# Kernel tuning notes

Measured on AMD Instinct MI355X. Metric: run time of the kernel, lower is better.

## Reference

```python
import jax
import jax.numpy as jnp
from jax import lax
import numpy as np

D_MODEL = 1024
BATCH = 4
SEQ = 4096
DEPTH = 4

SSM_WIDTH = D_MODEL // 2
SSM_GROUP = 16
SSM_GROUPS = SSM_WIDTH // SSM_GROUP
SSM_STATE = 64
DT_MIN = 1e-3
DT_MAX = 1e-1
CONV_CH = D_MODEL // 2
CONV_K = 3
HEAD_DIM = 64
N_HEADS = (D_MODEL // 2) // HEAD_DIM
N_KV_HEADS = 2
GQA = N_HEADS // N_KV_HEADS
ATTN_WIDTH = N_HEADS * HEAD_DIM
KV_WIDTH = N_KV_HEADS * HEAD_DIM
CMP_BLOCK = 32
SEL_BLOCK = 64
N_SELECT = 16
WINDOW = 512
CMP_HIDDEN = 256
Q_CHUNK = 64
FORCE_SCORE = 1e4
NSA_BRANCHES = 3
MIX_BRANCHES = 3
D_FF = -(-8 * D_MODEL // (3 * 256)) * 256
RMS_EPS = 1e-6
IN_WIDTH = SSM_WIDTH + 3 * CONV_CH + ATTN_WIDTH + 6 * KV_WIDTH + N_HEADS * NSA_BRANCHES + MIX_BRANCHES * D_MODEL


def rms_norm(x, g):
    xf = x.astype(jnp.float32)
    y = xf * lax.rsqrt(jnp.mean(xf * xf, axis=-1, keepdims=True) + RMS_EPS)
    return (y * g.astype(jnp.float32)).astype(x.dtype)


def masked_softmax(s, mask):
    s = jnp.where(mask, s, -jnp.inf)
    m = jnp.max(s, axis=-1, keepdims=True)
    m = jnp.where(jnp.isfinite(m), m, 0.0)
    e = jnp.exp(s - m)
    return e / jnp.maximum(jnp.sum(e, axis=-1, keepdims=True), 1e-30)


def split_projection(z):
    sizes = ([SSM_WIDTH, CONV_CH, CONV_CH, CONV_CH, ATTN_WIDTH] + [KV_WIDTH] * 6
             + [N_HEADS * NSA_BRANCHES, MIX_BRANCHES * D_MODEL])
    return jnp.split(z, np.cumsum(sizes)[:-1].tolist(), axis=-1)


def s5_mixer(u, lam_re, lam_im, b_re, b_im, c_re, c_im, d_skip, log_dt, w_glu):
    bsz, seq, _ = u.shape
    f32 = jnp.float32
    uf = u.astype(f32).reshape(bsz, seq, SSM_GROUPS, SSM_GROUP)
    lam = lax.complex(lam_re.astype(f32), lam_im.astype(f32))
    dt = jnp.exp(log_dt.astype(f32))[:, None]
    lam_bar = jnp.exp(lam * dt)
    b = lax.complex(b_re.astype(f32), b_im.astype(f32))
    b_bar = ((lam_bar - 1.0) / lam)[..., None] * b
    c = lax.complex(c_re.astype(f32), c_im.astype(f32))
    bu = jnp.einsum('bsgh,gph->bsgp', uf.astype(jnp.complex64), b_bar)
    a = jnp.broadcast_to(lam_bar, bu.shape)

    def combine(left, right):
        a_l, b_l = left
        a_r, b_r = right
        return a_r * a_l, a_r * b_l + b_r

    _, states = lax.associative_scan(combine, (a, bu), axis=1)
    y = jnp.einsum('bsgp,ghp->bsgh', states, c).real + d_skip.astype(f32).reshape(SSM_GROUPS, SSM_GROUP) * uf
    y = jax.nn.gelu(y.reshape(bsz, seq, SSM_WIDTH)).astype(u.dtype)
    y_lin, y_gate = jnp.split(y @ w_glu, 2, axis=-1)
    return y_lin * jax.nn.sigmoid(y_gate)


def short_conv_mixer(xin, gate_b, gate_c, conv_w, w_out):
    z = gate_c * xin
    z = lax.conv_general_dilated(z, conv_w[:, None, :], window_strides=(1,), padding=[(CONV_K - 1, 0)],
                                 dimension_numbers=('NWC', 'WIO', 'NWC'), feature_group_count=CONV_CH)
    return (gate_b * z) @ w_out


def nsa_mixer(q, k_cmp, v_cmp, k_sel, v_sel, k_win, v_win, gate_logits,
              q_norm_g, k_norm_g, cmp_pe, cmp_w1, cmp_w2, w_o):
    bsz, seq, _ = q.shape
    f32 = jnp.float32
    scale = HEAD_DIM ** -0.5
    pos = jnp.arange(seq)

    def heads(t, n):
        return t.reshape(bsz, seq, n, HEAD_DIM)

    q = rms_norm(heads(q, N_HEADS), q_norm_g).reshape(bsz, seq, N_KV_HEADS, GQA, HEAD_DIM)

    n_cmp = seq // CMP_BLOCK

    def compress(t, which):
        blocks = heads(t, N_KV_HEADS).reshape(bsz, n_cmp, CMP_BLOCK, N_KV_HEADS, HEAD_DIM) + cmp_pe[which][:, None, :]
        blocks = blocks.transpose(0, 1, 3, 2, 4).reshape(bsz, n_cmp, N_KV_HEADS, CMP_BLOCK * HEAD_DIM)
        return jax.nn.gelu(blocks @ cmp_w1[which]) @ cmp_w2[which]

    kc = rms_norm(compress(k_cmp, 0), k_norm_g[0])
    vc = compress(v_cmp, 1)
    s = jnp.einsum('bqhgd,bchd->bhgqc', q, kc).astype(f32) * scale
    cmp_end = (jnp.arange(n_cmp) + 1) * CMP_BLOCK - 1
    p_cmp = masked_softmax(s, cmp_end[None, :] <= pos[:, None])
    o_cmp = jnp.einsum('bhgqc,bchd->bqhgd', p_cmp.astype(vc.dtype), vc)

    n_blocks = seq // SEL_BLOCK
    n_top = min(N_SELECT, n_blocks)
    imp = jnp.sum(p_cmp, axis=2).reshape(bsz, N_KV_HEADS, seq, n_blocks, SEL_BLOCK // CMP_BLOCK).sum(-1)
    blk = jnp.arange(n_blocks)[None, :]
    cur = (pos // SEL_BLOCK)[:, None]
    forced = (blk == 0) | (blk == cur) | (blk == cur - 1)
    visible = blk * SEL_BLOCK <= pos[:, None]
    imp = jnp.where(forced, FORCE_SCORE, jnp.where(visible, imp, -jnp.inf))
    _, sel_idx = lax.top_k(imp, n_top)

    ks_blocks = rms_norm(heads(k_sel, N_KV_HEADS), k_norm_g[1]).reshape(
        bsz, n_blocks, SEL_BLOCK, N_KV_HEADS, HEAD_DIM).transpose(0, 3, 1, 2, 4)
    vs_blocks = heads(v_sel, N_KV_HEADS).reshape(
        bsz, n_blocks, SEL_BLOCK, N_KV_HEADS, HEAD_DIM).transpose(0, 3, 1, 2, 4)
    pad = ((0, 0), (WINDOW, 0), (0, 0), (0, 0))
    kw_pad = jnp.pad(rms_norm(heads(k_win, N_KV_HEADS), k_norm_g[2]), pad)
    vw_pad = jnp.pad(heads(v_win, N_KV_HEADS), pad)
    b_ix = jnp.arange(bsz)[:, None, None, None]
    h_ix = jnp.arange(N_KV_HEADS)[None, :, None, None]
    n_sel_keys = n_top * SEL_BLOCK

    def query_chunk(c):
        start = c * Q_CHUNK
        t = start + jnp.arange(Q_CHUNK)
        qc = lax.dynamic_slice_in_dim(q, start, Q_CHUNK, axis=1)
        idx = lax.dynamic_slice_in_dim(sel_idx, start, Q_CHUNK, axis=2)
        kg = ks_blocks[b_ix, h_ix, idx].reshape(bsz, N_KV_HEADS, Q_CHUNK, n_sel_keys, HEAD_DIM)
        vg = vs_blocks[b_ix, h_ix, idx].reshape(bsz, N_KV_HEADS, Q_CHUNK, n_sel_keys, HEAD_DIM)
        key_pos = (idx[..., None] * SEL_BLOCK + jnp.arange(SEL_BLOCK)).reshape(bsz, N_KV_HEADS, Q_CHUNK, n_sel_keys)
        s_sel = jnp.einsum('bqhgd,bhqkd->bhgqk', qc, kg).astype(f32) * scale
        p_sel = masked_softmax(s_sel, (key_pos <= t[:, None])[:, :, None])
        o_sel = jnp.einsum('bhgqk,bhqkd->bqhgd', p_sel.astype(vg.dtype), vg)
        kwc = lax.dynamic_slice_in_dim(kw_pad, start, Q_CHUNK + WINDOW, axis=1)
        vwc = lax.dynamic_slice_in_dim(vw_pad, start, Q_CHUNK + WINDOW, axis=1)
        wpos = (start - WINDOW + jnp.arange(Q_CHUNK + WINDOW))[None, :]
        wmask = (wpos <= t[:, None]) & (wpos > t[:, None] - WINDOW) & (wpos >= 0)
        s_win = jnp.einsum('bqhgd,bkhd->bhgqk', qc, kwc).astype(f32) * scale
        p_win = masked_softmax(s_win, wmask)
        o_win = jnp.einsum('bhgqk,bkhd->bqhgd', p_win.astype(vwc.dtype), vwc)
        return o_sel, o_win

    o_sel, o_win = lax.map(query_chunk, jnp.arange(seq // Q_CHUNK))

    def unchunk(o):
        return jnp.moveaxis(o, 0, 1).reshape(bsz, seq, N_KV_HEADS, GQA, HEAD_DIM)

    g = jax.nn.sigmoid(gate_logits.astype(f32)).reshape(bsz, seq, N_KV_HEADS, GQA, NSA_BRANCHES).astype(q.dtype)
    o = g[..., 0:1] * o_cmp + g[..., 1:2] * unchunk(o_sel) + g[..., 2:3] * unchunk(o_win)
    return o.reshape(bsz, seq, ATTN_WIDTH) @ w_o


def setup_inputs(seed: int = 0) -> dict:
    key = jax.random.key(seed)
    ks = jax.random.split(key, 24)
    f32 = jnp.float32
    nl, G, P, H = DEPTH, SSM_GROUPS, SSM_STATE, SSM_GROUP

    def nrm(k, shape, scale):
        return scale * jax.random.normal(k, shape, f32)

    return {
        'x': nrm(ks[0], (BATCH, SEQ, D_MODEL), 1.0),
        'mix_norm_g': 1.0 + nrm(ks[1], (nl, D_MODEL), 0.02),
        'w_in': nrm(ks[2], (nl, D_MODEL, IN_WIDTH), D_MODEL ** -0.5),
        'ssm_lam_re': -0.5 + nrm(ks[3], (nl, G, P), 0.01),
        'ssm_lam_im': jnp.pi * jnp.arange(P, dtype=f32) + nrm(ks[4], (nl, G, P), 0.01),
        'ssm_b_re': nrm(ks[5], (nl, G, P, H), (2 * H) ** -0.5),
        'ssm_b_im': nrm(ks[6], (nl, G, P, H), (2 * H) ** -0.5),
        'ssm_c_re': nrm(ks[7], (nl, G, H, P), 0.5 ** 0.5),
        'ssm_c_im': nrm(ks[8], (nl, G, H, P), 0.5 ** 0.5),
        'ssm_d': nrm(ks[9], (nl, SSM_WIDTH), 1.0),
        'ssm_log_dt': jax.random.uniform(ks[10], (nl, G), f32, float(np.log(DT_MIN)), float(np.log(DT_MAX))),
        'ssm_w_glu': nrm(ks[11], (nl, SSM_WIDTH, 2 * D_MODEL), SSM_WIDTH ** -0.5),
        'conv_w': nrm(ks[12], (nl, CONV_K, CONV_CH), CONV_K ** -0.5),
        'conv_w_out': nrm(ks[13], (nl, CONV_CH, D_MODEL), CONV_CH ** -0.5),
        'q_norm_g': 1.0 + nrm(ks[14], (nl, HEAD_DIM), 0.02),
        'k_norm_g': 1.0 + nrm(ks[15], (nl, NSA_BRANCHES, HEAD_DIM), 0.02),
        'cmp_pe': nrm(ks[16], (nl, 2, CMP_BLOCK, HEAD_DIM), 0.1),
        'cmp_w1': nrm(ks[17], (nl, 2, CMP_BLOCK * HEAD_DIM, CMP_HIDDEN), (CMP_BLOCK * HEAD_DIM) ** -0.5),
        'cmp_w2': nrm(ks[18], (nl, 2, CMP_HIDDEN, HEAD_DIM), CMP_HIDDEN ** -0.5),
        'nsa_w_o': nrm(ks[19], (nl, ATTN_WIDTH, D_MODEL), ATTN_WIDTH ** -0.5),
        'w_out': nrm(ks[20], (nl, D_MODEL, D_MODEL), D_MODEL ** -0.5),
        'ffn_norm_g': 1.0 + nrm(ks[21], (nl, D_MODEL), 0.02),
        'ffn_w_gate_up': nrm(ks[22], (nl, D_MODEL, 2 * D_FF), D_MODEL ** -0.5),
        'ffn_w_down': nrm(ks[23], (nl, D_FF, D_MODEL), D_FF ** -0.5),
    }


def reference(x, mix_norm_g, w_in, ssm_lam_re, ssm_lam_im, ssm_b_re, ssm_b_im, ssm_c_re, ssm_c_im,
              ssm_d, ssm_log_dt, ssm_w_glu, conv_w, conv_w_out, q_norm_g, k_norm_g, cmp_pe, cmp_w1,
              cmp_w2, nsa_w_o, w_out, ffn_norm_g, ffn_w_gate_up, ffn_w_down):
    bsz, seq, _ = x.shape
    for i in range(DEPTH):
        h = rms_norm(x, mix_norm_g[i])
        (u, c_b, c_c, c_x, q, k_c, v_c, k_s, v_s, k_w, v_w, nsa_gates, mix_gates) = split_projection(h @ w_in[i])
        y_ssm = s5_mixer(u, ssm_lam_re[i], ssm_lam_im[i], ssm_b_re[i], ssm_b_im[i], ssm_c_re[i], ssm_c_im[i],
                         ssm_d[i], ssm_log_dt[i], ssm_w_glu[i])
        y_conv = short_conv_mixer(c_x, c_b, c_c, conv_w[i], conv_w_out[i])
        y_attn = nsa_mixer(q, k_c, v_c, k_s, v_s, k_w, v_w, nsa_gates, q_norm_g[i], k_norm_g[i],
                           cmp_pe[i], cmp_w1[i], cmp_w2[i], nsa_w_o[i])
        gates = jax.nn.sigmoid(mix_gates.astype(jnp.float32)).astype(x.dtype).reshape(bsz, seq, MIX_BRANCHES, D_MODEL)
        mixed = gates[:, :, 0] * y_ssm + gates[:, :, 1] * y_conv + gates[:, :, 2] * y_attn
        x = x + mixed @ w_out[i]
        h = rms_norm(x, ffn_norm_g[i])
        f_gate, f_up = jnp.split(h @ ffn_w_gate_up[i], 2, axis=-1)
        x = x + (jax.nn.silu(f_gate) * f_up) @ ffn_w_down[i]
    return x
```

## Files before the change

### kernel.hip

```cpp
#include <hip/hip_runtime.h>
#include <hip/hip_cooperative_groups.h>
#include <stdint.h>
#include <cstdio>
#include <cstring>
namespace cg = cooperative_groups;

#ifndef MEGA
#define MEGA 1
#endif

typedef unsigned short bf16_t;
typedef short bf16x8 __attribute__((ext_vector_type(8)));
typedef float f32x4 __attribute__((ext_vector_type(4)));

#define T_TOK 16384
#define SEQL 4096
#define DM 1024
#define ZLD 6528
#define NIN 6424
#define DFF 2816
#define DEPTH 4
#define LDH 1088
#define LD5 576
#define LDA 2880
// ... 175 lines not shown
      _Pragma("unroll") for (int m = 0; m < 4; ++m) \
        _Pragma("unroll") for (int n = 0; n < 4; ++n) acc[m][n] = __builtin_amdgcn_mfma_f32_16x16x32_bf16(bfr[n], af[m], acc[m][n], 0, 0, 0); } } while (0)
  GLOAD0(ap, bp);
  GLOAD1(ap + kstepA, bp + 64);
  LSTORE0(smem + st_off);
  __syncthreads();
#pragma nounroll
  for (int kt = 0; kt < nk; kt += 2) {
    { const int t2 = (kt + 2 < nk) ? kt + 2 : nk - 1; const bf16_t* ap2 = ap + t2 * kstepA; const bf16_t* bp2 = bp + t2 * 64; GLOAD0(ap2, bp2); }
    __builtin_amdgcn_sched_barrier(0);
    COMPUTE(0);
    LSTORE1(smem + 32768 + st_off);
    __syncthreads();
    { const int t3 = (kt + 3 < nk) ? kt + 3 : nk - 1; const bf16_t* ap2 = ap + t3 * kstepA; const bf16_t* bp2 = bp + t3 * 64; GLOAD1(ap2, bp2); }
    __builtin_amdgcn_sched_barrier(0);
    COMPUTE(32768);
    LSTORE0(smem + st_off);
    __syncthreads();
  }
#undef GLOAD0
#undef GLOAD1
#undef LSTORE0
#undef LSTORE1
#undef COMPUTE
#undef GLQ
#undef LSQ
#undef GLREP
#undef LSREP
}

__device__ __forceinline__ void gemm_main_shallow(const bf16_t* __restrict__ A, int lda, const bf16_t* __restrict__ Bt, int ldb, int K, f32x4 (&acc)[4][4], char* smem) {
  const int tid = TIDX, lane = tid & 63, wave = tid >> 6, wr = wave >> 1, wc = wave & 1, l15 = lane & 15, q4 = lane >> 4;
  const int lrow = tid >> 3, lch = tid & 7;
  const bf16_t* ap = A + (size_t)lrow * lda + lch * 8;
  const bf16_t* bp = Bt + (size_t)lrow * ldb + lch * 8;
  const size_t sa = (size_t)32 * lda, sb = (size_t)32 * ldb;
  uint4 ra0, ra1, ra2, ra3, rb0, rb1, rb2, rb3;
  int nk = K >> 6;
  asm volatile("" : "+s"(nk));
  const int st_off = lds_off(lrow, lch);
  const int sw = (l15 >> 1) & 7;
  const int fr0 = l15 * 128 + (((q4 ^ (sw & 3)) << 4) | ((sw >> 2) << 6));
  const int a_off = wr * 8192 + fr0, b_off = 16384 + wc * 8192 + fr0;
#define GLOAD(AP, BP) do { ra0 = *(const uint4*)(AP); ra1 = *(const uint4*)((AP) + sa); ra2 = *(const uint4*)((AP) + 2 * sa); ra3 = *(const uint4*)((AP) + 3 * sa); \
                           rb0 = *(const uint4*)(BP); rb1 = *(const uint4*)((BP) + sb); rb2 = *(const uint4*)((BP) + 2 * sb); rb3 = *(const uint4*)((BP) + 3 * sb); } while (0)
#define LSTORE(PS) do { *(uint4*)(PS) = ra0; *(uint4*)((PS) + 4096) = ra1; *(uint4*)((PS) + 8192) = ra2; *(uint4*)((PS) + 12288) = ra3; \
                        *(uint4*)((PS) + 16384) = rb0; *(uint4*)((PS) + 20480) = rb1; *(uint4*)((PS) + 24576) = rb2; *(uint4*)((PS) + 28672) = rb3; } while (0)
  GLOAD(ap, bp);
  LSTORE(smem + st_off);
  __syncthreads();
#pragma nounroll
  for (int kt = 0; kt < nk; ++kt) {
    const int bo = (kt & 1) * 32768;
    const bool more = kt + 1 < nk;
    if (more) { const bf16_t* ap2 = ap + (kt + 1) * 64; const bf16_t* bp2 = bp + (kt + 1) * 64; GLOAD(ap2, bp2); }
#pragma unroll
    for (int ks = 0; ks < 2; ++ks) {
      bf16x8 af[4], bfr[4];
      const char* pa = smem + bo + (a_off ^ (ks * 64));
      const char* pb = smem + bo + (b_off ^ (ks * 64));
#pragma unroll
      for (int m = 0; m < 4; ++m) af[m] = *(const bf16x8*)(pa + m * 2048);
#pragma unroll
      for (int n = 0; n < 4; ++n) bfr[n] = *(const bf16x8*)(pb + n * 2048);
#pragma unroll
      for (int m = 0; m < 4; ++m)
#pragma unroll
        for (int n = 0; n < 4; ++n) acc[m][n] = __builtin_amdgcn_mfma_f32_16x16x32_bf16(bfr[n], af[m], acc[m][n], 0, 0, 0);
    }
    if (more) { char* ps = smem + (bo ^ 32768) + st_off; LSTORE(ps); }
    __syncthreads();
  }
#undef GLOAD
#undef LSTORE
}

__device__ __forceinline__ void zero_acc(f32x4 (&acc)[4][4]) {
#pragma unroll
  for (int m = 0; m < 4; ++m)
#pragma unroll
    for (int n = 0; n < 4; ++n) acc[m][n] = (f32x4){0.f, 0.f, 0.f, 0.f};
}
__device__ __forceinline__ bool tile_coords(int u, int nN, int& tm, int& tn) {
  const int xcd = u & 7, loc = u >> 3;
  const int sb = loc >> 6, mi = loc & 7, ni = (loc >> 3) & 7;
  tm = xcd * 16 + (sb & 1) * 8 + mi; tn = (sb >> 1) * 8 + ni;
  return tn < nN;
}
__device__ __forceinline__ int tile_slots(int nN) { return 128 * ((nN + 7) & ~7); }
#define EPI_SETUP const int lane_ = TIDX & 63, wave_ = TIDX >> 6; const int rbase = tm * 128 + (wave_ >> 1) * 64 + (lane_ & 15); const int cbase = tn * 128 + (wave_ & 1) * 64 + (lane_ >> 4) * 4;

__device__ void phase_gemm_in(const Params& P, char* smem) {
  for (int u = BIDX; u < tile_slots(51); u += gridDim.x) {
    int tm, tn; if (!tile_coords(u, 51, tm, tn)) continue;
    f32x4 acc[4][4]; zero_acc(acc);
    gemm_main(P.hbuf + (size_t)tm * 128 * LDH, LDH, P.Wt_in + (size_t)tn * 128 * LDH, LDH, DM, acc, smem);
    EPI_SETUP
    const bool is_gate = (tn >= ZC_MIX / 128) && (tn < ZC_NG / 128);
#pragma unroll
    for (int m = 0; m < 4; ++m)
#pragma unroll
      for (int n = 0; n < 4; ++n) {
        const int row = rbase + m * 16, col = cbase + n * 16;
        f32x4 v = acc[m][n];
        if (is_gate) { v[0] = sigmoidf_(v[0]); v[1] = sigmoidf_(v[1]); v[2] = sigmoidf_(v[2]); v[3] = sigmoidf_(v[3]); }
        uint2 w; w.x = pack2(v[0], v[1]); w.y = pack2(v[2], v[3]);
        *(uint2*)(smem + (row - tm * 128) * 272 + (col - tn * 128) * 2) = w;
      }
    __syncthreads();
    {
      const int tid = TIDX;
#pragma unroll
      for (int i = 0; i < 8; ++i) {
        const int id = tid + 256 * i, r = id >> 4, c16 = id & 15;
        const uint4 v = *(const uint4*)(smem + r * 272 + c16 * 16);
        *(uint4*)(P.z + (size_t)(tm * 128 + r) * ZLD + tn * 128 + c16 * 8) = v;
      }
    }
    __syncthreads();
  }
}
__device__ void phase_gemm_resid(const Params& P, const bf16_t* A, int lda, const bf16_t* Bt, int K, char* smem, float alpha = 1.0f) {
  for (int u = BIDX; u < tile_slots(8); u += gridDim.x) {
    int tm, tn; if (!tile_coords(u, 8, tm, tn)) continue;
    f32x4 acc[4][4]; zero_acc(acc);
    gemm_main(A + (size_t)tm * 128 * lda, lda, Bt + (size_t)tn * 128 * (K + 64), K + 64, K, acc, smem);
    EPI_SETUP
#pragma unroll
    for (int m = 0; m < 4; ++m)
#pragma unroll
      for (int n = 0; n < 4; ++n) {
        const int row = rbase + m * 16, col = cbase + n * 16;
        float4* p = (float4*)(P.x + (size_t)row * DM + col);
        float4 v = *p;
        v.x += alpha * acc[m][n][0]; v.y += alpha * acc[m][n][1]; v.z += alpha * acc[m][n][2]; v.w += alpha * acc[m][n][3];
        *p = v;
      }
  }
}
__device__ void phase_gemm_gateup(const Params& P, char* smem) {
  bf16_t* act = P.z;
  for (int u = BIDX; u < tile_slots(44); u += gridDim.x) {
    int tm, tn; if (!tile_coords(u, 44, tm, tn)) continue;
    f32x4 acc[4][4]; zero_acc(acc);
    gemm_main(P.hbuf + (size_t)tm * 128 * LDH, LDH, P.Wt_gu + (size_t)tn * 128 * LDH, LDH, DM, acc, smem);
    const int lane_ = TIDX & 63, wave_ = TIDX >> 6;
    const int rbase = tm * 128 + (wave_ >> 1) * 64 + (lane_ & 15);
    const int cbase = tn * 64 + (wave_ & 1) * 32 + (lane_ >> 4) * 4;
#pragma unroll
    for (int m = 0; m < 4; ++m)
#pragma unroll
      for (int n = 0; n < 2; ++n) {
        const int row = rbase + m * 16, col = cbase + n * 16;
        float o[4];
#pragma unroll
        for (int r = 0; r < 4; ++r) { const float gq = acc[m][n][r]; o[r] = gq * sigmoidf_(gq) * acc[m][n + 2][r]; }
        uint2 w; w.x = pack2(o[0], o[1]); w.y = pack2(o[2], o[3]);
        *(uint2*)(smem + (row - tm * 128) * 144 + (col - tn * 64) * 2) = w;
      }
    __syncthreads();
    {
      const int tid = TIDX;
#pragma unroll
      for (int i = 0; i < 4; ++i) {
        const int id = tid + 256 * i, r = id >> 3, c8 = id & 7;
        const uint4 v = *(const uint4*)(smem + r * 144 + c8 * 16);
        *(uint4*)(act + (size_t)(tm * 128 + r) * LDA + tn * 64 + c8 * 8) = v;
      }
    }
    __syncthreads();
  }
}
__device__ void phase_gemm_cmp1(const Params& P, char* smem, int u0, int ustride) {
  for (int u = u0; u < 32; u += ustride) {
    const int which = u >> 4, rem = u & 15, tm = rem & 7, tn = rem >> 3;
    f32x4 acc[4][4]; zero_acc(acc);
    const int tid = TIDX, lrow = tid >> 3, lch = tid & 7;
    const bf16_t* ap = P.z + ((size_t)(tm * 64 + (lrow >> 1)) * 32) * ZLD + (which ? ZC_VC : ZC_KC) + (lrow & 1) * 64 + lch * 8;
    gemm_main<true>(ap, (size_t)512 * ZLD, P.Wt_c1 + (size_t)which * 256 * LDC + (size_t)tn * 128 * LDC, LDC, 2048, acc, smem, (size_t)ZLD);
    EPI_SETUP
#pragma unroll
    for (int m = 0; m < 4; ++m)
#pragma unroll
      for (int n = 0; n < 4; ++n) {
        const int row = rbase + m * 16, col = cbase + n * 16;
        const float4 bb = *(const float4*)(P.cbias + which * 256 + col);
        uint2 w; w.x = pack2(gelu_tanh(acc[m][n][0] + bb.x), gelu_tanh(acc[m][n][1] + bb.y)); w.y = pack2(gelu_tanh(acc[m][n][2] + bb.z), gelu_tanh(acc[m][n][3] + bb.w));
        *(uint2*)(P.hid + (size_t)which * 1024 * 256 + (size_t)row * 256 + col) = w;
      }
  }
}
__device__ void phase_cmp_bias(const Params& P, int layer) {
  const int lane = TIDX & 63, wave = TIDX >> 6;
  for (int o = BIDX * 4 + wave; o < 512; o += gridDim.x * 4) {
    const int which = o >> 8, col = o & 255;
    const float* pe = P.in[16] + (size_t)(layer * 2 + which) * 2048;
    const float* w1 = P.in[17] + (size_t)(layer * 2 + which) * 2048 * 256 + col;
    float acc = 0.f;
    for (int k = lane; k < 2048; k += 64) acc += pe[k] * w1[(size_t)k * 256];
#pragma unroll
    for (int o2 = 32; o2 >= 1; o2 >>= 1) acc += __shfl_xor(acc, o2);
    if (lane == 0) P.cbias[o] = acc;
  }
}
__device__ __forceinline__ void merge_stage_gates(const bf16_t* __restrict__ zg, int tm, int tn, char* smem) {
  const int tid = TIDX;
#pragma unroll
  for (int i = 0; i < 8; ++i) {
    const int id = tid + 256 * i, r = id >> 4, c16 = id & 15;
    *(uint4*)(smem + r * 272 + c16 * 16) = *(const uint4*)(zg + (size_t)(tm * 128 + r) * ZLD + tn * 128 + c16 * 8);
  }
}
__device__ void phase_merge(const Params& P, char* smem) {
  for (int u = BIDX; u < tile_slots(8); u += gridDim.x) {
    int tm, tn; if (!tile_coords(u, 8, tm, tn)) continue;
    const int lane_ = TIDX & 63, wave_ = TIDX >> 6;
    const int loff = ((wave_ >> 1) * 64 + (lane_ & 15)) * 272 + ((wave_ & 1) * 64 + (lane_ >> 4) * 4) * 2;
    uint2 hreg[4][4];
    {
      f32x4 a0[4][4], a1[4][4]; zero_acc(a0); zero_acc(a1);
      gemm_main_shallow(P.ys + (size_t)tm * 128 * LD5, LD5, P.Wt_glu + (size_t)tn * 128 * LD5, LD5, 512, a0, smem);
      gemm_main_shallow(P.ys + (size_t)tm * 128 * LD5, LD5, P.Wt_glu + (size_t)(1024 + tn * 128) * LD5, LD5, 512, a1, smem);
      merge_stage_gates(P.z + ZC_MIX, tm, tn, smem);
      __syncthreads();
#pragma unroll
      for (int m = 0; m < 4; ++m)
#pragma unroll
        for (int n = 0; n < 4; ++n) {
          const uint2 gw = *(const uint2*)(smem + loff + m * 16 * 272 + n * 32);
          hreg[m][n].x = pack2(lo2f(gw.x) * a0[m][n][0] * sigmoidf_(a1[m][n][0]), hi2f(gw.x) * a0[m][n][1] * sigmoidf_(a1[m][n][1]));
          hreg[m][n].y = pack2(lo2f(gw.y) * a0[m][n][2] * sigmoidf_(a1[m][n][2]), hi2f(gw.y) * a0[m][n][3] * sigmoidf_(a1[m][n][3]));
        }
      __syncthreads();
    }
    int nbr = 3;
    asm volatile("" : "+s"(nbr));
    for (int br = 1; br < nbr; ++br) {
      f32x4 a1[4][4]; zero_acc(a1);
      const bf16_t* A = (br == 1) ? P.cv : P.ob;
      const bf16_t* B = (br == 1) ? P.Wt_conv : P.Wt_o;
      gemm_main_shallow(A + (size_t)tm * 128 * LD5, LD5, B + (size_t)tn * 128 * LD5, LD5, 512, a1, smem);
      merge_stage_gates(P.z + ZC_MIX + br * 1024, tm, tn, smem);
      __syncthreads();
#pragma unroll
      for (int m = 0; m < 4; ++m)
#pragma unroll
        for (int n = 0; n < 4; ++n) {
          const uint2 gw = *(const uint2*)(smem + loff + m * 16 * 272 + n * 32);
          const uint2 hv = hreg[m][n];
          hreg[m][n].x = pack2(lo2f(hv.x) + lo2f(gw.x) * a1[m][n][0], hi2f(hv.x) + hi2f(gw.x) * a1[m][n][1]);
          hreg[m][n].y = pack2(lo2f(hv.y) + lo2f(gw.y) * a1[m][n][2], hi2f(hv.y) + hi2f(gw.y) * a1[m][n][3]);
        }
      __syncthreads();
    }
#pragma unroll
    for (int m = 0; m < 4; ++m)
#pragma unroll
      for (int n = 0; n < 4; ++n) *(uint2*)(smem + loff + m * 16 * 272 + n * 32) = hreg[m][n];
    __syncthreads();
    {
      const int tid = TIDX;
#pragma unroll
      for (int i = 0; i < 8; ++i) {
        const int id = tid + 256 * i, r = id >> 4, c16 = id & 15;
        *(uint4*)(P.hbuf + (size_t)(tm * 128 + r) * LDH + tn * 128 + c16 * 8) = *(const uint4*)(smem + r * 272 + c16 * 16);
      }
    }
    __syncthreads();
  }
}

// ... 144 lines not shown
    const int c2 = tid * 2;
    const float w00 = cw[c2], w01 = cw[c2 + 1], w10 = cw[512 + c2], w11 = cw[512 + c2 + 1], w20 = cw[1024 + c2], w21 = cw[1024 + c2 + 1];
    float p2a = 0.f, p2b = 0.f, p1a = 0.f, p1b = 0.f;
    if (s0 >= 2) {
      const uint32_t cc2 = *(const uint32_t*)(z + (size_t)(tok0 - 2) * ZLD + ZC_CC + c2), cx2 = *(const uint32_t*)(z + (size_t)(tok0 - 2) * ZLD + ZC_CX + c2);
      const uint32_t cc1 = *(const uint32_t*)(z + (size_t)(tok0 - 1) * ZLD + ZC_CC + c2), cx1 = *(const uint32_t*)(z + (size_t)(tok0 - 1) * ZLD + ZC_CX + c2);
      p2a = lo2f(cc2) * lo2f(cx2); p2b = hi2f(cc2) * hi2f(cx2); p1a = lo2f(cc1) * lo2f(cx1); p1b = hi2f(cc1) * hi2f(cx1);
    }
#pragma unroll 4
    for (int t = 0; t < 64; ++t) {
      const size_t ro = (size_t)(tok0 + t) * ZLD;
      const uint32_t cb = *(const uint32_t*)(z + ro + ZC_CB + c2), cc = *(const uint32_t*)(z + ro + ZC_CC + c2), cx = *(const uint32_t*)(z + ro + ZC_CX + c2);
      const float p0a = lo2f(cc) * lo2f(cx), p0b = hi2f(cc) * hi2f(cx);
      const float oa = lo2f(cb) * (w00 * p2a + w10 * p1a + w20 * p0a), ob_ = hi2f(cb) * (w01 * p2b + w11 * p1b + w21 * p0b);
      *(uint32_t*)(P.cv + (size_t)(tok0 + t) * LD5 + c2) = pack2(oa, ob_);
      p2a = p1a; p2b = p1b; p1a = p0a; p1b = p0b;
    }
  }
  {
    const float* qg = P.in[14] + (size_t)layer * 64;
    const int d8 = (tid & 7) * 8;
    float gq[8];
#pragma unroll
    for (int j = 0; j < 8; ++j) gq[j] = qg[d8 + j] * (0.125f * 1.44269504089f);
#pragma unroll 2
    for (int it = 0; it < 16; ++it) {
      const int row = it * 32 + (tid >> 3), t = row >> 3, h = row & 7;
      float f[8]; load8(z + (size_t)(tok0 + t) * ZLD + ZC_Q + h * 64 + d8, f);
      float ss = 0.f;
#pragma unroll
      for (int j = 0; j < 8; ++j) ss += f[j] * f[j];
      ss += __shfl_xor(ss, 1); ss += __shfl_xor(ss, 2); ss += __shfl_xor(ss, 4);
      const float r = rsqrtf(ss * (1.0f / 64.f) + RMS_EPS);
#pragma unroll
      for (int j = 0; j < 8; ++j) f[j] = f[j] * r * gq[j];
      store8(P.qn + (size_t)(tok0 + t) * 512 + h * 64 + d8, f);
    }
  }
  {
    const float* kg = P.in[15] + (size_t)layer * 3 * 64;
    const int d8 = (tid & 7) * 8;
#pragma unroll 2
    for (int it = 0; it < 8; ++it) {
      const int row = it * 32 + (tid >> 3), which = row >> 7, t = (row >> 1) & 63, kvh = row & 1;
      float f[8]; load8(z + (size_t)(tok0 + t) * ZLD + (which ? ZC_KW : ZC_KS) + kvh * 64 + d8, f);
      float ss = 0.f;
#pragma unroll
      for (int j = 0; j < 8; ++j) ss += f[j] * f[j];
      ss += __shfl_xor(ss, 1); ss += __shfl_xor(ss, 2); ss += __shfl_xor(ss, 4);
      const float r = rsqrtf(ss * (1.0f / 64.f) + RMS_EPS);
#pragma unroll
      for (int j = 0; j < 8; ++j) f[j] = f[j] * r * kg[(1 + which) * 64 + d8 + j];
      bf16_t* dst = (which ? P.kwn : P.ksn) + ((size_t)(b * 2 + kvh) * SEQL + s0 + t) * 64 + d8;
      store8(dst, f);
    }
  }
  {
    bf16_t* lt = (bf16_t*)smem;
    for (int which = 0; which < 2; ++which) {
      __syncthreads();
      {
        const int c8 = (tid & 15) * 8;
#pragma unroll
        for (int it = 0; it < 4; ++it) {
          const int t = it * 16 + (tid >> 4);
          const uint4 w = *(const uint4*)(z + (size_t)(tok0 + t) * ZLD + (which ? ZC_VW : ZC_VS) + c8);
          uint32_t* d = (uint32_t*)(lt + t * 130 + c8);
          d[0] = w.x; d[1] = w.y; d[2] = w.z; d[3] = w.w;
        }
      }
      __syncthreads();
      const int lane = tid & 63, wave = tid >> 6;
      bf16_t* dstb = which ? P.vwT : P.vsT;
#pragma unroll 4
      for (int it = 0; it < 32; ++it) {
        const int row = it * 4 + wave;
        dstb[((size_t)(b * 2) * 64 + row) * LDV + s0 + lane] = lt[lane * 130 + row];
      }
    }
  }
}
__device__ void phase_prep(const Params& P, int layer, char* smem) {
  const int bid = BIDX;
  if (bid < 32) phase_gemm_cmp1(P, smem, bid, 32);
  else if (bid < 288) { prep_unit(P, layer, bid - 32, smem); }
  else phase_convert_late(P, layer, smem, bid - 288, gridDim.x - 288);
}

__device__ void phase_cmp2(const Params& P, int layer) {
  const int lane = TIDX & 63, wave = TIDX >> 6;
  for (int wu = BIDX * 4 + wave; wu < 2048; wu += gridDim.x * 4) {
    const int which = wu >> 10, row = wu & 1023;
    const float* w2 = P.in[18] + (size_t)(layer * 2 + which) * 256 * 64;
    const bf16_t* hr = P.hid + (size_t)which * 1024 * 256 + (size_t)row * 256;
    float acc = 0.f;
#pragma unroll 8
    for (int k = 0; k < 256; ++k) acc += bf2f(hr[k]) * w2[k * 64 + lane];
    const int kvh = row & 1, bc = row >> 1, b = bc >> 7, c = bc & 127;
    if (which == 0) {
      float ss = acc * acc;
#pragma unroll
      for (int o = 32; o >= 1; o >>= 1) ss += __shfl_xor(ss, o);
      const float r = rsqrtf(ss * (1.0f / 64.f) + RMS_EPS);
      const float v = acc * r * P.in[15][(size_t)layer * 3 * 64 + lane];
      P.kc[((size_t)(b * 2 + kvh) * 128 + c) * 64 + lane] = (bf16_t)(pack2(v, 0.f) & 0xffff);
    } else {
      P.vcT[((size_t)(b * 2 + kvh) * 64 + lane) * 128 + c] = (bf16_t)(pack2(acc, 0.f) & 0xffff);
    }
  }
}

#define NEGBIG (-1e30f)
#define NQ 2
__device__ __forceinline__ void attn_load_tiles(const bf16_t* __restrict__ Kp, const bf16_t* __restrict__ Vp, int vstride, char* KT, char* VT) {
  const int tid = TIDX;
  const int row = tid >> 3, ch = tid & 7;
  const int so = lds_off(row, ch);
  const uint4 k0 = *(const uint4*)(Kp + (size_t)row * 64 + ch * 8), k1 = *(const uint4*)(Kp + (size_t)(row + 32) * 64 + ch * 8);
  const uint4 v0 = *(const uint4*)(Vp + (size_t)row * vstride + ch * 8), v1 = *(const uint4*)(Vp + (size_t)(row + 32) * vstride + ch * 8);
  *(uint4*)(KT + so) = k0; *(uint4*)(KT + so + 4096) = k1;
  *(uint4*)(VT + so) = v0; *(uint4*)(VT + so + 4096) = v1;
}
#define KV_ISSUE(Kp, Vp, vstride) do { const int tid_ = TIDX; const int row_ = tid_ >> 3, ch_ = tid_ & 7; \
    rk0 = *(const uint4*)((Kp) + (size_t)row_ * 64 + ch_ * 8); rk1 = *(const uint4*)((Kp) + (size_t)(row_ + 32) * 64 + ch_ * 8); \
    rv0 = *(const uint4*)((Vp) + (size_t)row_ * (vstride) + ch_ * 8); rv1 = *(const uint4*)((Vp) + (size_t)(row_ + 32) * (vstride) + ch_ * 8); } while (0)
#define KV_STORE() do { const int tid_ = TIDX; const int so_ = lds_off(tid_ >> 3, tid_ & 7); \
    *(uint4*)(KT + so_) = rk0; *(uint4*)(KT + so_ + 4096) = rk1; *(uint4*)(VT + so_) = rv0; *(uint4*)(VT + so_ + 4096) = rv1; } while (0)
__device__ __forceinline__ void attn_scores(const char* KT, int kfr0, const bf16x8 (&qf)[NQ][2], f32x4 (&S)[4][NQ]) {
#pragma unroll
  for (int mk = 0; mk < 4; ++mk)
#pragma unroll
    for (int nq = 0; nq < NQ; ++nq) S[mk][nq] = (f32x4){0.f, 0.f, 0.f, 0.f};
#pragma unroll
  for (int ks = 0; ks < 2; ++ks) {
    const char* pk = KT + (kfr0 ^ (ks * 64));
#pragma unroll
    for (int mk = 0; mk < 4; ++mk) {
      const bf16x8 kf = *(const bf16x8*)(pk + mk * 2048);
#pragma unroll
      for (int nq = 0; nq < NQ; ++nq) S[mk][nq] = __builtin_amdgcn_mfma_f32_16x16x32_bf16(kf, qf[nq][ks], S[mk][nq], 0, 0, 0);
    }
  }
}
__device__ __forceinline__ void attn_pv(const char* VT, int vfr0, const f32x4 (&S)[4][NQ], f32x4 (&O)[4][NQ]) {
#pragma unroll
  for (int s2 = 0; s2 < 2; ++s2) {
    bf16x8 pf[NQ];
#pragma unroll
    for (int nq = 0; nq < NQ; ++nq) {
      union { uint32_t u[4]; bf16x8 v; } cvt;
      cvt.u[0] = pack2(S[2 * s2][nq][0], S[2 * s2][nq][1]); cvt.u[1] = pack2(S[2 * s2][nq][2], S[2 * s2][nq][3]);
      cvt.u[2] = pack2(S[2 * s2 + 1][nq][0], S[2 * s2 + 1][nq][1]); cvt.u[3] = pack2(S[2 * s2 + 1][nq][2], S[2 * s2 + 1][nq][3]);
      pf[nq] = cvt.v;
    }
    const char* pv0 = VT + (vfr0 ^ (s2 * 64));
    const char* pv1 = VT + (vfr0 ^ (s2 * 64) ^ 32);
#pragma unroll
    for (int md = 0; md < 4; ++md) {
      union { uint2 h[2]; bf16x8 v; } vv;
      vv.h[0] = *(const uint2*)(pv0 + md * 2048);
      vv.h[1] = *(const uint2*)(pv1 + md * 2048);
#pragma unroll
      for (int nq = 0; nq < NQ; ++nq) O[md][nq] = __builtin_amdgcn_mfma_f32_16x16x32_bf16(vv.v, pf[nq], O[md][nq], 0, 0, 0);
    }
  }
}
__device__ __forceinline__ void attn_mask(f32x4 (&S)[4][NQ], int mode, int selbits, int hb, int posbase, int kbase, int l15, int q4) {
#pragma unroll
  for (int nq = 0; nq < NQ; ++nq) {
    const int rr = nq * 16 + l15;
    const bool rs = (selbits >> nq) & 1;
    const int lim = (posbase + rr + 1) >> 5;
#pragma unroll
    for (int mk = 0; mk < 4; ++mk)
#pragma unroll
      for (int r = 0; r < 4; ++r) {
        const int kk = mk * 16 + q4 * 4 + r;
        bool valid = rs;
        if (mode == 1) valid = valid && (kk <= hb + rr);
        else if (mode == 2) valid = valid && (kk > hb + rr);
// ... 174 lines not shown
      attn_pv(VTc, vfr0, S, O);
      if (last) break;
      { char* KT = smem + (pb ^ 1) * 32768; char* VT = KT + 8192; KV_STORE(); }
      j = jn; last = (rem == 0); jn = last ? j : __builtin_ctzll(rem); rem &= rem - 1;
      KV_ISSUE(kb + (size_t)jn * 64 * 64, vb + jn * 64, LDV);
      __syncthreads();
      pb ^= 1;
    }
  }
#pragma unroll
  for (int nq = 0; nq < NQ; ++nq) {
    float lt = l[nq]; lt += __shfl_xor(lt, 16); lt += __shfl_xor(lt, 32);
    const float sc = sigmoidf_(bf2f(P.z[(tok0 + nq * 16 + l15) * ZLD + ZC_NG + h * 3 + 1])) / fmaxf(lt, 1e-30f);
#pragma unroll
    for (int md = 0; md < 4; ++md) {
      const uint2 ov = oreg[md][nq];
      oreg[md][nq].x = pack2(lo2f(ov.x) + O[md][nq][0] * sc, hi2f(ov.x) + O[md][nq][1] * sc);
      oreg[md][nq].y = pack2(lo2f(ov.y) + O[md][nq][2] * sc, hi2f(ov.y) + O[md][nq][3] * sc);
    }
  }
  attn_reset(m, l, O);
  {
    const bf16_t* kb = P.kwn + (size_t)(b * 2 + kvh) * SEQL * 64;
    const bf16_t* vb = P.vwT + (size_t)(b * 2 + kvh) * 64 * LDV;
    const int j0 = (c - 8 > 0) ? (c - 8) : 0;
    int j = j0;
    KV_ISSUE(kb + (size_t)j * 64 * 64, vb + j * 64, LDV);
    __syncthreads();
    KV_STORE();
    int jn = (j < c) ? j + 1 : j;
    KV_ISSUE(kb + (size_t)jn * 64 * 64, vb + jn * 64, LDV);
    __syncthreads();
    int pb = 0;
    for (;;) {
      const char* KTc = smem + pb * 32768; const char* VTc = KTc + 8192;
      __builtin_amdgcn_sched_barrier(0);
      attn_scores(KTc, kfr0, qf, S);
      if (j == c) attn_mask(S, 1, 3, hb, posbase, 0, l15, q4);
      else if (j == c - 8) attn_mask(S, 2, 3, hb, posbase, 0, l15, q4);
      attn_softmax_step(S, m, l, O, true);
      attn_pv(VTc, vfr0, S, O);
      if (j == c) break;
      { char* KT = smem + (pb ^ 1) * 32768; char* VT = KT + 8192; KV_STORE(); }
      j = jn; jn = (j < c) ? j + 1 : j;
      KV_ISSUE(kb + (size_t)jn * 64 * 64, vb + jn * 64, LDV);
      __syncthreads();
      pb ^= 1;
    }
  }
#pragma unroll
  for (int nq = 0; nq < NQ; ++nq) {
    float lt = l[nq]; lt += __shfl_xor(lt, 16); lt += __shfl_xor(lt, 32);
    const float sc = sigmoidf_(bf2f(P.z[(tok0 + nq * 16 + l15) * ZLD + ZC_NG + h * 3 + 2])) / fmaxf(lt, 1e-30f);
#pragma unroll
    for (int md = 0; md < 4; ++md) {
      const uint2 ov = oreg[md][nq];
      uint2 w; w.x = pack2(lo2f(ov.x) + O[md][nq][0] * sc, hi2f(ov.x) + O[md][nq][1] * sc); w.y = pack2(lo2f(ov.y) + O[md][nq][2] * sc, hi2f(ov.y) + O[md][nq][3] * sc);
      *(uint2*)(P.ob + (tok0 + nq * 16 + l15) * LD5 + h * 64 + md * 16 + q4 * 4) = w;
    }
  }
}
__device__ void phase_attn_s5(const Params& P, int layer, char* smem, int pass) {
  if (BIDX < 128) { s5_unit(P, layer, BIDX, smem); }
  unsigned* ctr = P.bar + 3600 + (layer * 2 + pass) * 56;
  volatile int* slot = (volatile int*)(smem + 65024);
  for (;;) {
    __syncthreads();
    if (threadIdx.x == 0) *slot = (int)atomicAdd(ctr, 1u);
    __syncthreads();
    const int u = __builtin_amdgcn_readfirstlane(*slot);
    if (u >= 1024) break;
    attn_unit(P, u, smem);
  }
}

#define NPHASE 11
__device__ __forceinline__ void run_phase(const Params& P, int layer, int ph, char* smem, float alpha = 1.0f) {
  switch (ph) {
    case 0: phase_convert(P, layer, smem); phase_cmp_bias(P, layer);
            phase_rmsnorm(layer == 0 ? P.in[0] : P.x, layer == 0 ? P.x : nullptr, P.in[1] + (size_t)layer * DM, P.hbuf); break;
    case 1: phase_gemm_in(P, smem); break;
    case 2: phase_prep(P, layer, smem); break;
    case 3: break;
    case 4: phase_cmp2(P, layer); break;
    case 5: phase_attn_s5(P, layer, smem, alpha == 0.0f ? 1 : 0); break;
    case 6: phase_merge(P, smem); break;
    case 7: phase_gemm_resid(P, P.hbuf, LDH, P.Wt_out, DM, smem, alpha); break;
    case 8: phase_rmsnorm(P.x, nullptr, P.in[21] + (size_t)layer * DM, P.hbuf); break;
    case 9: phase_gemm_gateup(P, smem); break;
    case 10: phase_gemm_resid(P, P.z, LDA, P.Wt_down, DFF, smem, alpha); break;
  }
}

#ifndef REPEAT_MASK
#define REPEAT_MASK 0
#endif
#if !MEGA
__global__ void __launch_bounds__(256, 2) k_phase(Params P, int layer, int ph) {
  __shared__ __attribute__((aligned(16))) char smem[65536];
  run_phase(P, layer, ph, smem);
}
#else
#define XB_TMO      128
#define XB_XCNT(j)  (256  + 64 * (j))
#define XB_XSUB(j)  (1280 + 64 * (j))
#define XB_XGEN(j)  (2304 + 64 * (j))
#define XB_TOP      3328
#define XB_TOPGEN   3392
#define XCD_BAR_WORDS 3456
#define XB_SPIN_CAP (1u << 22)
__device__ __forceinline__ unsigned xb_ld(unsigned* p)              { return __hip_atomic_load(p, __ATOMIC_RELAXED, __HIP_MEMORY_SCOPE_AGENT); }
__device__ __forceinline__ unsigned xb_add(unsigned* p, unsigned v) { return __hip_atomic_fetch_add(p, v, __ATOMIC_RELAXED, __HIP_MEMORY_SCOPE_AGENT); }
__device__ __forceinline__ unsigned xb_xcc_id() { return (unsigned)__builtin_amdgcn_s_getreg((3 << 11) | 20) & 0xFu; }
#define XB_SPIN(cond, bar) do { unsigned _sp = 0; while (cond) { __builtin_amdgcn_s_sleep(1); \
    if ((++_sp & 255u) == 0u) { if (xb_ld(&(bar)[XB_TMO])) break; if (_sp > XB_SPIN_CAP) { atomicAdd(&(bar)[XB_TMO], 1u); break; } } } } while (0)
struct XcdBarrier { unsigned* bar; unsigned x, nloc, nx; };
__device__ __forceinline__ void xcd_barrier_complete(unsigned* bar, unsigned x, unsigned& nloc, unsigned& nx) {
  const unsigned G = gridDim.x;
  unsigned sum, cnt, mine, sp = 0u;
  for (;;) {
    sum = 0u; cnt = 0u; mine = 0u;
#pragma unroll
    for (unsigned j = 0; j < 16; ++j) { const unsigned c = xb_ld(&bar[XB_XCNT(j)]); sum += c; cnt += (c > 0u) ? 1u : 0u; mine = (j == x) ? c : mine; }
    if (sum == G) break;
    __builtin_amdgcn_s_sleep(1);
    if ((++sp & 255u) == 0u) { if (xb_ld(&bar[XB_TMO])) break; if (sp > XB_SPIN_CAP) { atomicAdd(&bar[XB_TMO], 1u); break; } }
  }
  nloc = mine > 0u ? mine : 1u; nx = cnt > 0u ? cnt : 1u;
}
__device__ __forceinline__ void xcd_barrier(const XcdBarrier& b) {
  asm volatile("s_waitcnt vmcnt(0)" ::: "memory");
  __syncthreads();
  if (threadIdx.x == 0) {
    unsigned* bar = b.bar;
    __builtin_amdgcn_s_waitcnt(0);
    const unsigned nloc = b.nloc, nx = b.nx;
    const unsigned old = xb_add(&bar[XB_XSUB(b.x)], 1u);
    const unsigned gen = old / nloc;
    if (old + 1u == (gen + 1u) * nloc) {
      __builtin_amdgcn_fence(__ATOMIC_RELEASE, "agent");
      asm volatile("s_waitcnt vmcnt(0)" ::: "memory");
      const unsigned og = xb_add(&bar[XB_TOP], 1u);
      const unsigned tg = og / nx;
      if (og + 1u == (tg + 1u) * nx) xb_add(&bar[XB_TOPGEN], 1u);
      else XB_SPIN(xb_ld(&bar[XB_TOPGEN]) == tg, bar);
      __builtin_amdgcn_fence(__ATOMIC_ACQUIRE, "agent");
      xb_add(&bar[XB_XGEN(b.x)], 1u);
      asm volatile("s_waitcnt vmcnt(0)" ::: "memory");
    } else {
      XB_SPIN(xb_ld(&bar[XB_XGEN(b.x)]) == gen, bar);
      __builtin_amdgcn_fence(__ATOMIC_ACQUIRE, "agent");
      asm volatile("s_waitcnt vmcnt(0)" ::: "memory");
    }
  }
  __syncthreads();
}

__global__ void __launch_bounds__(256, 2) k_mega(Params P) {
  __shared__ __attribute__((aligned(16))) char smem[65536];
  if (P.x == nullptr) { cg::this_grid().sync(); }
  XcdBarrier xb; xb.bar = P.bar; xb.x = xb_xcc_id(); xb.nloc = 1u; xb.nx = 1u;
  if (threadIdx.x == 0) { (void)xb_add(&P.bar[XB_XCNT(xb.x)], 1u); xcd_barrier_complete(P.bar, xb.x, xb.nloc, xb.nx); }
  for (int layer = 0; layer < DEPTH; ++layer) {
    for (int ph = 0; ph < NPHASE; ++ph) {
      if (ph == 3) continue;
      run_phase(P, layer, ph, smem);
      if ((REPEAT_MASK >> ph) & 1) { xcd_barrier(xb); run_phase(P, layer, ph, smem, 0.0f); }
// ... 62 lines not shown
```

Baseline: 5.790 ms.

## Split-K the compression MLP GEMM and compact tail tile scheduling

The compression-MLP first GEMM is split four ways along K, giving 128 work units instead of 32. Partial sums go to an fp32 scratch buffer, and the next phase reduces them with the bias, GELU and the second projection. The prep phase is rebalanced: more blocks run the GEMM and then help with late conversion. Tile scheduling no longer pads partial column groups to a full 8-wide super-block, so tail slots are not wasted. The cost is extra fp32 partial-sum traffic and a reduction step in the cmp2 phase.

```diff
diff --git a/kernel.hip b/kernel.hip
--- a/kernel.hip
+++ b/kernel.hip
@@ -281,12 +281,17 @@
     for (int n = 0; n < 4; ++n) acc[m][n] = (f32x4){0.f, 0.f, 0.f, 0.f};
 }
 __device__ __forceinline__ bool tile_coords(int u, int nN, int& tm, int& tn) {
-  const int xcd = u & 7, loc = u >> 3;
-  const int sb = loc >> 6, mi = loc & 7, ni = (loc >> 3) & 7;
-  tm = xcd * 16 + (sb & 1) * 8 + mi; tn = (sb >> 1) * 8 + ni;
-  return tn < nN;
-}
-__device__ __forceinline__ int tile_slots(int nN) { return 128 * ((nN + 7) & ~7); }
+  const int nfull = nN >> 3, full = nfull * 1024, xcd = u & 7;
+  if (u < full) {
+    const int loc = u >> 3, sb = loc >> 6, mi = loc & 7, ni = (loc >> 3) & 7;
+    tm = xcd * 16 + (sb & 1) * 8 + mi; tn = (sb >> 1) * 8 + ni;
+    return true;
+  }
+  const int loc = (u - full) >> 3;
+  tm = xcd * 16 + (loc & 15); tn = nfull * 8 + (loc >> 4);
+  return (loc >> 4) < (nN & 7);
+}
+__device__ __forceinline__ int tile_slots(int nN) { return 1024 * (nN >> 3) + ((nN & 7) ? 512 : 0); }
 #define EPI_SETUP const int lane_ = TIDX & 63, wave_ = TIDX >> 6; const int rbase = tm * 128 + (wave_ >> 1) * 64 + (lane_ & 15); const int cbase = tn * 128 + (wave_ & 1) * 64 + (lane_ >> 4) * 4;
 
 __device__ void phase_gemm_in(const Params& P, char* smem) {
@@ -371,21 +376,20 @@
   }
 }
 __device__ void phase_gemm_cmp1(const Params& P, char* smem, int u0, int ustride) {
-  for (int u = u0; u < 32; u += ustride) {
-    const int which = u >> 4, rem = u & 15, tm = rem & 7, tn = rem >> 3;
+  float* hidp = (float*)P.acmp;
+  for (int u = u0; u < 128; u += ustride) {
+    const int kq = u & 3, r5 = u >> 2, which = r5 >> 4, rem = r5 & 15, tm = rem & 7, tn = rem >> 3;
     f32x4 acc[4][4]; zero_acc(acc);
     const int tid = TIDX, lrow = tid >> 3, lch = tid & 7;
-    const bf16_t* ap = P.z + ((size_t)(tm * 64 + (lrow >> 1)) * 32) * ZLD + (which ? ZC_VC : ZC_KC) + (lrow & 1) * 64 + lch * 8;
-    gemm_main<true>(ap, (size_t)512 * ZLD, P.Wt_c1 + (size_t)which * 256 * LDC + (size_t)tn * 128 * LDC, LDC, 2048, acc, smem, (size_t)ZLD);
+    const bf16_t* ap = P.z + ((size_t)(tm * 64 + (lrow >> 1)) * 32 + kq * 8) * ZLD + (which ? ZC_VC : ZC_KC) + (lrow & 1) * 64 + lch * 8;
+    gemm_main<true>(ap, (size_t)512 * ZLD, P.Wt_c1 + (size_t)which * 256 * LDC + (size_t)tn * 128 * LDC + kq * 512, LDC, 512, acc, smem, (size_t)ZLD);
     EPI_SETUP
 #pragma unroll
     for (int m = 0; m < 4; ++m)
 #pragma unroll
       for (int n = 0; n < 4; ++n) {
         const int row = rbase + m * 16, col = cbase + n * 16;
-        const float4 bb = *(const float4*)(P.cbias + which * 256 + col);
-        uint2 w; w.x = pack2(gelu_tanh(acc[m][n][0] + bb.x), gelu_tanh(acc[m][n][1] + bb.y)); w.y = pack2(gelu_tanh(acc[m][n][2] + bb.z), gelu_tanh(acc[m][n][3] + bb.w));
-        *(uint2*)(P.hid + (size_t)which * 1024 * 256 + (size_t)row * 256 + col) = w;
+        *(f32x4*)(hidp + ((size_t)(kq * 2 + which) * 1024 + row) * 256 + col) = acc[m][n];
       }
   }
 }
@@ -696,20 +700,29 @@
 }
 __device__ void phase_prep(const Params& P, int layer, char* smem) {
   const int bid = BIDX;
-  if (bid < 32) phase_gemm_cmp1(P, smem, bid, 32);
-  else if (bid < 288) { prep_unit(P, layer, bid - 32, smem); }
-  else phase_convert_late(P, layer, smem, bid - 288, gridDim.x - 288);
-}
-
-__device__ void phase_cmp2(const Params& P, int layer) {
+  if (bid < 128) { phase_gemm_cmp1(P, smem, bid, 128); __syncthreads(); phase_convert_late(P, layer, smem, 128 + bid, 256); }
+  else if (bid < 384) { prep_unit(P, layer, bid - 128, smem); }
+  else phase_convert_late(P, layer, smem, bid - 384, 256);
+}
+
+__device__ void phase_cmp2(const Params& P, int layer, char* smem) {
   const int lane = TIDX & 63, wave = TIDX >> 6;
+  const float* hidp = (const float*)P.acmp;
+  float* hs = (float*)(smem + wave * 1024);
   for (int wu = BIDX * 4 + wave; wu < 2048; wu += gridDim.x * 4) {
     const int which = wu >> 10, row = wu & 1023;
     const float* w2 = P.in[18] + (size_t)(layer * 2 + which) * 256 * 64;
-    const bf16_t* hr = P.hid + (size_t)which * 1024 * 256 + (size_t)row * 256;
+#pragma unroll
+    for (int i = 0; i < 4; ++i) {
+      const int k = lane + 64 * i;
+      float sv = P.cbias[which * 256 + k];
+#pragma unroll
+      for (int kq = 0; kq < 4; ++kq) sv += hidp[((size_t)(kq * 2 + which) * 1024 + row) * 256 + k];
+      hs[k] = gelu_tanh(sv);
+    }
     float acc = 0.f;
 #pragma unroll 8
-    for (int k = 0; k < 256; ++k) acc += bf2f(hr[k]) * w2[k * 64 + lane];
+    for (int k = 0; k < 256; ++k) acc += hs[k] * w2[k * 64 + lane];
     const int kvh = row & 1, bc = row >> 1, b = bc >> 7, c = bc & 127;
     if (which == 0) {
       float ss = acc * acc;
@@ -1050,7 +1063,7 @@
     case 1: phase_gemm_in(P, smem); break;
     case 2: phase_prep(P, layer, smem); break;
     case 3: break;
-    case 4: phase_cmp2(P, layer); break;
+    case 4: phase_cmp2(P, layer, smem); break;
     case 5: phase_attn_s5(P, layer, smem, alpha == 0.0f ? 1 : 0); break;
     case 6: phase_merge(P, smem); break;
     case 7: phase_gemm_resid(P, P.hbuf, LDH, P.Wt_out, DM, smem, alpha); break;
```

New measurement: 5.645 ms. 1.03x faster.
